# Kernel optimization log

Hardware: AMD Instinct MI355X
Metric: run time of the kernel (lower is better)

## Reference

```python
import math
import jax, jax.numpy as jnp
from jax import lax
import numpy as np

D_MODEL = 1024
BATCH = 2
SEQ = 8192
DEPTH = 2

GRID_W = 64
CTX_LEN = 256
SSM_WIDTH = 3 * D_MODEL // 8
SSM_GROUP = 16
SSM_GROUPS = SSM_WIDTH // SSM_GROUP
SSM_STATE = 64
FNET_WIDTH = D_MODEL // 4
FNET_GROUPS = 4
FNET_GROUP = FNET_WIDTH // FNET_GROUPS
HEAD_DIM = 64
NA_WIDTH = 3 * D_MODEL // 8
NA_HEADS = NA_WIDTH // HEAD_DIM
IN_WIDTH = SSM_WIDTH + FNET_WIDTH + 3 * NA_WIDTH
NA_ROWS_MAX = 8
NA_COLS = 16
RPB_ROWS = 2 * NA_ROWS_MAX - 1
RPB_COLS = 2 * NA_COLS - 1
ROPE_BASE = 10000.0
D_FF = -(-8 * D_MODEL // (3 * 256)) * 256
EPS = 1e-6


def rmsnorm(x, g):
    x32 = x.astype(jnp.float32)
    y = x32 * lax.rsqrt(jnp.mean(x32 * x32, axis=-1, keepdims=True) + EPS)
    return (y * g.astype(jnp.float32)).astype(x.dtype)


def modulate(x, shift, scale):
    return x * (1 + scale) + shift


def axial_rope(x, row, col):
    half = HEAD_DIM // 2
    quarter = half // 2
    freqs = ROPE_BASE ** (-jnp.arange(quarter, dtype=jnp.float32) / quarter)

    def rot(xs, pos):
        ang = pos.astype(jnp.float32)[:, None] * freqs
        cos = jnp.cos(ang)[None, :, None, :]
        sin = jnp.sin(ang)[None, :, None, :]
        x1, x2 = xs[..., :quarter], xs[..., quarter:]
        return jnp.concatenate([x1 * cos - x2 * sin, x2 * cos + x1 * sin], axis=-1)

    x32 = x.astype(jnp.float32)
    return jnp.concatenate([rot(x32[..., :half], row), rot(x32[..., half:], col)], axis=-1).astype(x.dtype)


def ssm_discretise(a_re, a_im, log_dt, b_re, b_im):
    lam = lax.complex(a_re.astype(jnp.float32), a_im.astype(jnp.float32))
    dt = jnp.exp(log_dt.astype(jnp.float32))[:, None]
    lam_bar = jnp.exp(lam * dt)
    bmat = lax.complex(b_re.astype(jnp.float32), b_im.astype(jnp.float32))
    b_bar = ((lam_bar - 1) / lam)[..., None] * bmat
    return lam_bar, b_bar


def ssm_scan(lam_bar, bu, h0, reverse):
    if h0 is not None:
        edge = -1 if reverse else 0
        bu = bu.at[:, edge].add(lam_bar * h0)
    a = jnp.broadcast_to(lam_bar, bu.shape)

    def combine(e1, e2):
        a1, b1 = e1
        a2, b2 = e2
        return a1 * a2, a2 * b1 + b2

    _, h = lax.associative_scan(combine, (a, bu), axis=1, reverse=reverse)
    return h


def s5_mixer(u, uc, a_re, a_im, log_dt, b_re, b_im, c_re, c_im, d_skip, w_glu, need_ctx_out):
    B, L, _ = u.shape
    Lc = uc.shape[1]
    u32 = u.astype(jnp.float32)
    uc32 = uc.astype(jnp.float32)
    ug = u32.reshape(B, L, SSM_GROUPS, SSM_GROUP).astype(jnp.complex64)
    ucg = uc32.reshape(B, Lc, SSM_GROUPS, SSM_GROUP).astype(jnp.complex64)
    dsk = d_skip.astype(jnp.float32)
    y = u32 * dsk
    yc = uc32 * dsk if need_ctx_out else None
    for direction in range(2):
        rev = direction == 1
        lam_bar, b_bar = ssm_discretise(a_re[direction], a_im[direction], log_dt[direction],
                                        b_re[direction], b_im[direction])
        cmat = lax.complex(c_re[direction].astype(jnp.float32), c_im[direction].astype(jnp.float32))
        hc = ssm_scan(lam_bar, jnp.einsum('gph,blgh->blgp', b_bar, ucg), None, rev)
        h0 = hc[:, 0] if rev else hc[:, -1]
        h = ssm_scan(lam_bar, jnp.einsum('gph,blgh->blgp', b_bar, ug), h0, rev)
        y = y + jnp.einsum('ghp,blgp->blgh', cmat, h).real.reshape(B, L, SSM_WIDTH)
        if need_ctx_out:
            yc = yc + jnp.einsum('ghp,blgp->blgh', cmat, hc).real.reshape(B, Lc, SSM_WIDTH)

    def glu(z):
        z = jax.nn.gelu(z).astype(u.dtype)
        return z * jax.nn.sigmoid(z @ w_glu)

    return glu(y), (glu(yc) if need_ctx_out else None)


def fnet_mixer(f, w_fourier):
    B, L, _ = f.shape
    fg = f.astype(jnp.float32).reshape(B, L, FNET_GROUPS, FNET_GROUP)
    mixed = jnp.fft.fft2(fg, axes=(1, 3), norm="ortho").real.reshape(B, L, FNET_WIDTH)
    return mixed.astype(f.dtype) @ w_fourier


def na_latent(q, k, v, kc, vc, rpb):
    B, L, H, d = q.shape
    R = L // GRID_W
    wr = min(NA_ROWS_MAX, R)
    nwin = wr * NA_COLS
    qg = q.reshape(B, R, GRID_W, H, d)
    kg = k.reshape(B, R, GRID_W, H, d)
    vg = v.reshape(B, R, GRID_W, H, d)
    cols = jnp.arange(GRID_W)
    col_start = jnp.clip(cols - NA_COLS // 2, 0, GRID_W - NA_COLS)
    col_idx = col_start[:, None] + jnp.arange(NA_COLS)
    dc = col_idx - cols[:, None] + (NA_COLS - 1)
    scale = d ** -0.5

    def row_block(args):
        r, q_row = args
        rs = jnp.clip(r - wr // 2, 0, R - wr)
        k_rows = lax.dynamic_slice_in_dim(kg, rs, wr, axis=1)
        v_rows = lax.dynamic_slice_in_dim(vg, rs, wr, axis=1)
        k_win = k_rows[:, :, col_idx]
        v_win = v_rows[:, :, col_idx]
        dr = rs + jnp.arange(wr) - r + (NA_ROWS_MAX - 1)
        bias = rpb[:, dr[:, None, None], dc[None]]
        bias = jnp.transpose(bias, (0, 2, 1, 3)).astype(jnp.float32)
        s_win = jnp.einsum('bqhd,bwqkhd->bhqwk', q_row, k_win).astype(jnp.float32) * scale + bias[None]
        s_win = s_win.reshape(B, H, GRID_W, nwin)
        s_ctx = jnp.einsum('bqhd,bchd->bhqc', q_row, kc).astype(jnp.float32) * scale
        p = jax.nn.softmax(jnp.concatenate([s_win, s_ctx], axis=-1), axis=-1).astype(q.dtype)
        p_win = p[..., :nwin].reshape(B, H, GRID_W, wr, NA_COLS)
        p_ctx = p[..., nwin:]
        return (jnp.einsum('bhqwk,bwqkhd->bqhd', p_win, v_win)
                + jnp.einsum('bhqc,bchd->bqhd', p_ctx, vc))

    o = lax.map(row_block, (jnp.arange(R), jnp.moveaxis(qg, 1, 0)))
    return jnp.moveaxis(o, 0, 1).reshape(B, L, H * d)


def na_context(qc, kc, vc):
    B, Lc, H, d = qc.shape
    s = jnp.einsum('bqhd,bkhd->bhqk', qc, kc).astype(jnp.float32) * d ** -0.5
    p = jax.nn.softmax(s, axis=-1).astype(qc.dtype)
    return jnp.einsum('bhqk,bkhd->bqhd', p, vc).reshape(B, Lc, H * d)


def swiglu(h, w_gate, w_up, w_down):
    return (jax.nn.silu(h @ w_gate) * (h @ w_up)) @ w_down


def trunk_layer(x, xc, c, c_ctx, row, col, w_mod, b_mod, g_pre_mix, g_post_mix, w_in,
                ssm_a_re, ssm_a_im, ssm_log_dt, ssm_b_re, ssm_b_im, ssm_c_re, ssm_c_im, ssm_d, w_glu,
                w_fourier, na_rpb, w_out, g_pre_ffn, g_post_ffn, w_ffn_gate, w_ffn_up, w_ffn_down, last):
    B, L, _ = x.shape
    Lc = xc.shape[1]
    mod = (jax.nn.silu(c) @ w_mod + b_mod)[:, None, :]
    mod_c = jax.nn.silu(c_ctx) @ w_mod + b_mod
    sh1, sc1, g1, sh2, sc2, g2 = jnp.split(mod, 6, axis=-1)
    sh1c, sc1c, g1c, sh2c, sc2c, g2c = jnp.split(mod_c, 6, axis=-1)

    h = modulate(rmsnorm(x, g_pre_mix), sh1, sc1) @ w_in
    hc = modulate(rmsnorm(xc, g_pre_mix), sh1c, sc1c) @ w_in
    splits = list(np.cumsum([SSM_WIDTH, FNET_WIDTH, NA_WIDTH, NA_WIDTH]))
    u, f, q, k, v = jnp.split(h, splits, axis=-1)
    uc, fc, qc, kc, vc = jnp.split(hc, splits, axis=-1)

    y_ssm, yc_ssm = s5_mixer(u, uc, ssm_a_re, ssm_a_im, ssm_log_dt, ssm_b_re, ssm_b_im,
                             ssm_c_re, ssm_c_im, ssm_d, w_glu, not last)
    y_fft = fnet_mixer(f, w_fourier)
    q = axial_rope(q.reshape(B, L, NA_HEADS, HEAD_DIM), row, col)
    k = axial_rope(k.reshape(B, L, NA_HEADS, HEAD_DIM), row, col)
    v = v.reshape(B, L, NA_HEADS, HEAD_DIM)
    kc = kc.reshape(B, Lc, NA_HEADS, HEAD_DIM)
    vc = vc.reshape(B, Lc, NA_HEADS, HEAD_DIM)
    y_na = na_latent(q, k, v, kc, vc, na_rpb)
    o = jnp.concatenate([y_ssm, y_fft, y_na], axis=-1) @ w_out
    x = x + g1 * rmsnorm(o, g_post_mix)
    if not last:
        y_fft_c = fnet_mixer(fc, w_fourier)
        y_na_c = na_context(qc.reshape(B, Lc, NA_HEADS, HEAD_DIM), kc, vc)
        oc = jnp.concatenate([yc_ssm, y_fft_c, y_na_c], axis=-1) @ w_out
        xc = xc + g1c * rmsnorm(oc, g_post_mix)

    x = x + g2 * rmsnorm(swiglu(modulate(rmsnorm(x, g_pre_ffn), sh2, sc2), w_ffn_gate, w_ffn_up, w_ffn_down), g_post_ffn)
    if not last:
        xc = xc + g2c * rmsnorm(swiglu(modulate(rmsnorm(xc, g_pre_ffn), sh2c, sc2c), w_ffn_gate, w_ffn_up, w_ffn_down), g_post_ffn)
    else:
        xc = None
    return x, xc


def setup_inputs(seed: int = 0) -> dict:
    key = jax.random.key(seed)
    ks = jax.random.split(key, 26)
    f32 = jnp.float32

    def nrm(k, shape, scale):
        return jax.random.normal(k, shape, f32) * scale

    G, P, Hc = SSM_GROUPS, SSM_STATE, SSM_GROUP
    n_idx = jnp.arange(P, dtype=f32)
    return {
        "x": nrm(ks[0], (BATCH, SEQ, D_MODEL), 1.0),
        "c": nrm(ks[1], (BATCH, D_MODEL), 1.0),
        "ctx": nrm(ks[2], (BATCH, CTX_LEN, D_MODEL), 1.0),
        "c_ctx": nrm(ks[3], (D_MODEL,), 1.0),
        "w_mod": nrm(ks[4], (DEPTH, D_MODEL, 6 * D_MODEL), D_MODEL ** -0.5),
        "b_mod": nrm(ks[5], (DEPTH, 6 * D_MODEL), 0.01),
        "g_pre_mix": 1.0 + nrm(ks[6], (DEPTH, D_MODEL), 0.1),
        "g_post_mix": 1.0 + nrm(ks[7], (DEPTH, D_MODEL), 0.1),
        "w_in": nrm(ks[8], (DEPTH, D_MODEL, IN_WIDTH), D_MODEL ** -0.5),
        "ssm_a_re": -0.5 + nrm(ks[9], (DEPTH, 2, G, P), 0.01),
        "ssm_a_im": math.pi * n_idx + nrm(ks[10], (DEPTH, 2, G, P), 0.01),
        "ssm_log_dt": jax.random.uniform(ks[11], (DEPTH, 2, G), f32, math.log(1e-3), math.log(1e-1)),
        "ssm_b_re": nrm(ks[12], (DEPTH, 2, G, P, Hc), (2 * Hc) ** -0.5),
        "ssm_b_im": nrm(ks[13], (DEPTH, 2, G, P, Hc), (2 * Hc) ** -0.5),
        "ssm_c_re": nrm(ks[14], (DEPTH, 2, G, Hc, P), (2 * P) ** -0.5),
        "ssm_c_im": nrm(ks[15], (DEPTH, 2, G, Hc, P), (2 * P) ** -0.5),
        "ssm_d": nrm(ks[16], (DEPTH, SSM_WIDTH), 1.0),
        "w_glu": nrm(ks[17], (DEPTH, SSM_WIDTH, SSM_WIDTH), SSM_WIDTH ** -0.5),
        "w_fourier": nrm(ks[18], (DEPTH, FNET_WIDTH, FNET_WIDTH), FNET_WIDTH ** -0.5),
        "na_rpb": nrm(ks[19], (DEPTH, NA_HEADS, RPB_ROWS, RPB_COLS), 0.02),
        "w_out": nrm(ks[20], (DEPTH, D_MODEL, D_MODEL), D_MODEL ** -0.5),
        "g_pre_ffn": 1.0 + nrm(ks[21], (DEPTH, D_MODEL), 0.1),
        "g_post_ffn": 1.0 + nrm(ks[22], (DEPTH, D_MODEL), 0.1),
        "w_ffn_gate": nrm(ks[23], (DEPTH, D_MODEL, D_FF), D_MODEL ** -0.5),
        "w_ffn_up": nrm(ks[24], (DEPTH, D_MODEL, D_FF), D_MODEL ** -0.5),
        "w_ffn_down": nrm(ks[25], (DEPTH, D_FF, D_MODEL), D_FF ** -0.5),
    }


def reference(x, c, ctx, c_ctx, w_mod, b_mod, g_pre_mix, g_post_mix, w_in,
              ssm_a_re, ssm_a_im, ssm_log_dt, ssm_b_re, ssm_b_im, ssm_c_re, ssm_c_im, ssm_d, w_glu,
              w_fourier, na_rpb, w_out, g_pre_ffn, g_post_ffn, w_ffn_gate, w_ffn_up, w_ffn_down):
    L = x.shape[1]
    t = jnp.arange(L)
    row = t // GRID_W
    col = t % GRID_W
# ... rest of the reference not shown
```

## Files before the change

kernel.hip:

```cpp
#include <hip/hip_runtime.h>
#include <hip/hip_bf16.h>
#include <hip/hip_cooperative_groups.h>
#include <cstdio>
#include <cstdint>
namespace cg = cooperative_groups;

#ifndef MK_MULTI
#define MK_MULTI 0
#endif

typedef __attribute__((ext_vector_type(8))) short bf16x8;
typedef __attribute__((ext_vector_type(4))) float f32x4;
typedef __attribute__((ext_vector_type(16))) float f32x16;
typedef unsigned short u16;

#define DEV __device__ __forceinline__


constexpr int DM = 1024, SEQ = 8192, LCX = 256;
constexpr int NLAT = 2 * SEQ, NCTX = 2 * LCX, MR = NLAT + NCTX;
constexpr int INW = 1792, DFF = 2816;
constexpr int TCH = 32, NCH = MR / TCH;
constexpr int NPH = 22;
constexpr float EPS = 1e-6f;

constexpr size_t al256(size_t x) { return (x + 255) & ~(size_t)255; }
constexpr size_t O_wt_in = 0;
constexpr size_t O_wt_out = O_wt_in + al256((size_t)INW * DM * 2);
constexpr size_t O_wt_glu = O_wt_out + al256((size_t)DM * DM * 2);
constexpr size_t O_wt_gu = O_wt_glu + al256((size_t)384 * 384 * 2);
constexpr size_t O_wt_dn = O_wt_gu + al256((size_t)2 * DFF * DM * 2);
constexpr size_t O_A_out = O_wt_dn + al256((size_t)DM * DFF * 2);
constexpr size_t O_A_end = O_A_out + al256((size_t)24 * 512 * 768 * 2);
constexpr size_t O_D128 = O_A_end + al256((size_t)24 * 256 * 512 * 2);
constexpr size_t O_D256 = O_D128 + al256(256 * 128 * 2);
constexpr size_t O_Tmat = O_D256 + al256(512 * 256 * 2);
constexpr size_t O_MWt = O_Tmat + al256((size_t)128 * 128 * 128 * 2);
constexpr size_t O_lamT = O_MWt + al256(256 * 512 * 2);
constexpr size_t O_Ktau = O_lamT + al256(2 * 24 * 64 * 2 * 4);
constexpr size_t O_mod = O_Ktau + al256((size_t)24 * 63 * 256 * 4);
constexpr size_t O_abuf = O_mod + al256(2 * 3 * 6144 * 4);
constexpr size_t O_xctx = O_abuf + al256((size_t)MR * DM * 2);
constexpr size_t O_bar = O_xctx + al256((size_t)NCTX * DM * 4);
constexpr size_t O_R = O_bar + al256(16384);
constexpr size_t O_ycat = O_R;
constexpr size_t O_UB = O_ycat + al256((size_t)MR * DM * 2);
constexpr size_t O_fbuf = O_UB + al256((size_t)24 * NCH * 768 * 2);
constexpr size_t O_qbuf = O_fbuf + al256((size_t)MR * 256 * 2);
constexpr size_t O_kbuf = O_qbuf + al256((size_t)MR * 384 * 2);
constexpr size_t O_vT = O_kbuf + al256((size_t)MR * 384 * 2);
constexpr size_t O_vTc = O_vT + al256((size_t)2 * 384 * SEQ * 2);
constexpr size_t O_E = O_vTc + al256((size_t)2 * 384 * LCX * 2);
constexpr size_t O_A1 = O_E + al256((size_t)24 * NCH * 256 * 4);
constexpr size_t O_Gbuf = O_A1 + al256((size_t)2 * 128 * 128 * 256 * 2);
constexpr size_t O_Rend = O_Gbuf + al256((size_t)MR * 512 * 2);
constexpr size_t O_zbuf = O_qbuf;
constexpr size_t O_hidden = O_R;
constexpr size_t O_obuf = O_R + al256((size_t)MR * DFF * 2);
constexpr size_t O_obuf_end = O_obuf + al256((size_t)MR * DM * 2);
constexpr size_t WS_NEED = O_Rend > O_obuf_end ? O_Rend : O_obuf_end;

struct Params {
  const float *x, *c, *ctx, *c_ctx, *w_mod, *b_mod, *g_pre_mix, *g_post_mix, *w_in;
  const float *a_re, *a_im, *log_dt, *b_re, *b_im, *c_re, *c_im, *ssm_d, *w_glu, *w_fourier, *rpb, *w_out;
  const float *g_pre_ffn, *g_post_ffn, *w_gate, *w_up, *w_down;
  float* out;
  char* ws;
  DEV u16* wt_in() const { return (u16*)(ws + O_wt_in); }
  DEV u16* wt_out() const { return (u16*)(ws + O_wt_out); }
  DEV u16* wt_glu() const { return (u16*)(ws + O_wt_glu); }
  DEV u16* wt_gu() const { return (u16*)(ws + O_wt_gu); }
  DEV u16* wt_dn() const { return (u16*)(ws + O_wt_dn); }
  DEV u16* A_out() const { return (u16*)(ws + O_A_out); }
  DEV u16* A_end() const { return (u16*)(ws + O_A_end); }
  DEV u16* D128() const { return (u16*)(ws + O_D128); }
  DEV u16* D256() const { return (u16*)(ws + O_D256); }
  DEV u16* Tmat() const { return (u16*)(ws + O_Tmat); }
  DEV u16* MWt() const { return (u16*)(ws + O_MWt); }
  DEV u16* abuf() const { return (u16*)(ws + O_abuf); }
  DEV u16* UB() const { return (u16*)(ws + O_UB); }
  DEV u16* fbuf() const { return (u16*)(ws + O_fbuf); }
  DEV u16* qbuf() const { return (u16*)(ws + O_qbuf); }
  DEV u16* kbuf() const { return (u16*)(ws + O_kbuf); }
  DEV u16* vT() const { return (u16*)(ws + O_vT); }
  DEV u16* vTc() const { return (u16*)(ws + O_vTc); }
  DEV u16* zbuf() const { return (u16*)(ws + O_zbuf); }
  DEV u16* A1() const { return (u16*)(ws + O_A1); }
  DEV u16* Gbuf() const { return (u16*)(ws + O_Gbuf); }
  DEV u16* ycat() const { return (u16*)(ws + O_ycat); }
  DEV u16* obuf() const { return (u16*)(ws + O_obuf); }
  DEV u16* hidden() const { return (u16*)(ws + O_hidden); }
  DEV float* lamT() const { return (float*)(ws + O_lamT); }
  DEV float* mod() const { return (float*)(ws + O_mod); }
  DEV float* xctx() const { return (float*)(ws + O_xctx); }
  DEV float* E() const { return (float*)(ws + O_E); }
  DEV float* Ktau() const { return (float*)(ws + O_Ktau); }
};

DEV int g_tid() { int t = threadIdx.x; asm volatile("" : "+v"(t)); return t; }
DEV u16 f2bf(float f) { unsigned u = __float_as_uint(f); u += 0x7fffu + ((u >> 16) & 1u); return (u16)(u >> 16); }
DEV float bf2f(u16 h) { return __uint_as_float(((unsigned)h) << 16); }
DEV unsigned pack2(float a, float b) { return (unsigned)f2bf(a) | ((unsigned)f2bf(b) << 16); }
DEV void store_bf4(u16* p, float a, float b, float c, float d) { uint2 v; v.x = pack2(a, b); v.y = pack2(c, d); *(uint2*)p = v; }
DEV float wave_sum(float v) {
#pragma unroll
  for (int o = 32; o >= 1; o >>= 1) v += __shfl_xor(v, o);
  return v;
}
DEV float hw_sin_rev(float r) { return __builtin_amdgcn_sinf(r); }
DEV float hw_cos_rev(float r) { return __builtin_amdgcn_cosf(r); }

template <int BMODE, class Epi>
DEV void gemm_tile(const u16* A, int lda, const u16* B, int ldb, int K, int n0, int m0, int mmax, char* smem,
                   const Epi& epi) {
  const int tid = g_tid(), lane = tid & 63, w = tid >> 6;
  const int wn = w & 1, wm = w >> 1;
  f32x16 acc[2][2];
#pragma unroll
  for (int i = 0; i < 2; ++i)
#pragma unroll
    for (int j = 0; j < 2; ++j)
#pragma unroll
      for (int r = 0; r < 16; ++r) acc[i][j][r] = 0.f;
  uint4 ra[4], rb[4];
  auto gload = [&](int k0) {
#pragma unroll
    for (int i = 0; i < 4; ++i) {
      int id = tid + 256 * i;
      int r = id >> 3, ch = id & 7;
      ra[i] = *(const uint4*)(A + (size_t)(n0 + r) * lda + k0 + ch * 8);
      if (BMODE == 0) {
        int m = m0 + r;
        m = m < mmax ? m : mmax - 1;
        rb[i] = *(const uint4*)(B + (size_t)m * ldb + k0 + ch * 8);
      } else if (BMODE == 2) {
        int k = k0 + ch * 8;
        rb[i] = *(const uint4*)(B + ((size_t)(k >> 4) * MR + (m0 + r)) * 16 + (k & 15));
      } else {
        int kk = id >> 4, nch = id & 15;
        rb[i] = *(const uint4*)(B + (size_t)(k0 + kk) * ldb + m0 + nch * 8);
      }
    }
  };
  auto sstore = [&](int buf) {
    char* sa = smem + buf * 32768;
    char* sb = sa + 16384;
#pragma unroll
    for (int i = 0; i < 4; ++i) {
      int id = tid + 256 * i;
      int r = id >> 3, ch = id & 7;
      *(uint4*)(sa + r * 128 + ((ch ^ (r & 7)) << 4)) = ra[i];
      if (BMODE != 1) {
        *(uint4*)(sb + r * 128 + ((ch ^ (r & 7)) << 4)) = rb[i];
      } else {
        int kk = id >> 4, nch = id & 15;
#pragma unroll
        for (int e = 0; e < 8; ++e) {
          unsigned wd = (e >> 1) == 0 ? rb[i].x : (e >> 1) == 1 ? rb[i].y : (e >> 1) == 2 ? rb[i].z : rb[i].w;
          u16 v = (u16)((e & 1) ? (wd >> 16) : (wd & 0xffffu));
          int n = nch * 8 + e;
          *(u16*)(sb + n * 128 + ((((kk >> 3) ^ (n & 7)) << 4) + (kk & 7) * 2)) = v;
        }
      }
    }
  };
  const int nk = K >> 6;
  gload(0);
  sstore(0);
  __syncthreads();
  for (int kt = 0; kt < nk; ++kt) {
    if (kt + 1 < nk) gload((kt + 1) << 6);
    const char* sa = smem + (kt & 1) * 32768;
    const char* sb = sa + 16384;
#pragma unroll
    for (int ks = 0; ks < 4; ++ks) {
      bf16x8 af[2], bfr[2];
      const int ch = ks * 2 + (lane >> 5);
#pragma unroll
      for (int i = 0; i < 2; ++i) {
        int row = wn * 64 + i * 32 + (lane & 31);
        af[i] = *(const bf16x8*)(sa + row * 128 + ((ch ^ (row & 7)) << 4));
      }
#pragma unroll
      for (int j = 0; j < 2; ++j) {
        int row = wm * 64 + j * 32 + (lane & 31);
        bfr[j] = *(const bf16x8*)(sb + row * 128 + ((ch ^ (row & 7)) << 4));
      }
#pragma unroll
      for (int i = 0; i < 2; ++i)
#pragma unroll
        for (int j = 0; j < 2; ++j)
          acc[i][j] = __builtin_amdgcn_mfma_f32_32x32x16_bf16(af[i], bfr[j], acc[i][j], 0, 0, 0);
    }
    if (kt + 1 < nk) sstore((kt + 1) & 1);
    __syncthreads();
  }
  epi(acc, n0 + wn * 64, m0 + wm * 64, lane);
}

typedef __attribute__((ext_vector_type(4))) unsigned u32x4;
#define BIG_GLOAD(S, K0)                                                       \
  S##a0 = *(const u32x4*)(ga + (K0));                                          \
  S##a1 = *(const u32x4*)(ga + (size_t)64 * lda + (K0));                       \
  S##a2 = *(const u32x4*)(ga + (size_t)128 * lda + (K0));                      \
  S##a3 = *(const u32x4*)(ga + (size_t)192 * lda + (K0));                      \
  S##b0 = *(const u32x4*)(gb + (K0));                                          \
  S##b1 = *(const u32x4*)(gb + (size_t)64 * ldb + (K0));                       \
  if (NJ >= 3) S##b2 = *(const u32x4*)(gb + (size_t)128 * ldb + (K0));         \
  if (NJ == 4) S##b3 = *(const u32x4*)(gb + (size_t)192 * ldb + (K0));
#define BIG_SSTORE(S, BUF)                                                     \
  *(u32x4*)(smem + (BUF) * 32768 + soff) = S##a0;                              \
  *(u32x4*)(smem + (BUF) * 32768 + soff + 4096) = S##a1;                       \
  *(u32x4*)(smem + (BUF) * 32768 + soff + 8192) = S##a2;                       \
  *(u32x4*)(smem + (BUF) * 32768 + soff + 12288) = S##a3;                      \
  *(u32x4*)(smem + (BUF) * 32768 + 16384 + soff) = S##b0;                      \
  *(u32x4*)(smem + (BUF) * 32768 + 16384 + soff + 4096) = S##b1;               \
  if (NJ >= 3) *(u32x4*)(smem + (BUF) * 32768 + 16384 + soff + 8192) = S##b2;  \
  if (NJ == 4) *(u32x4*)(smem + (BUF) * 32768 + 16384 + soff + 12288) = S##b3;
template <int NJ, class Epi>
DEV void gemm_big(const u16* A, int lda, const u16* B, int ldb, int K, int n0, int m0, char* smem, const Epi& epi) {
  const int tid = g_tid(), lane = tid & 63, w = tid >> 6;
  const int wn = w & 1, wm = w >> 1;
  f32x16 acc[4][NJ];
#pragma unroll
  for (int i = 0; i < 4; ++i)
#pragma unroll
    for (int j = 0; j < NJ; ++j)
#pragma unroll
      for (int r = 0; r < 16; ++r) acc[i][j][r] = 0.f;
  u32x4 pa0, pa1, pa2, pa3, pb0, pb1, pb2, pb3, qa0, qa1, qa2, qa3, qb0, qb1, qb2, qb3;
  pb2 = pb3 = qb2 = qb3 = u32x4{0u, 0u, 0u, 0u};
  const int lrow = tid >> 2, lch = tid & 3;
  const u16* ga = A + (size_t)(n0 + lrow) * lda + lch * 8;
  const u16* gb = B + (size_t)(m0 + lrow) * ldb + lch * 8;
  const int soff = lrow * 64 + ((lch ^ ((lrow >> 2) & 3)) << 4);
  const int frow = lane & 31, fhi = lane >> 5;
  const int sw = (frow >> 2) & 3;
  const unsigned lds0 = (unsigned)(uintptr_t)((__attribute__((address_space(3))) char*)smem);
  const unsigned aA0 = lds0 + (wn * 128 + frow) * 64 + (((0 + fhi) ^ sw) << 4);
  const unsigned aA1 = lds0 + (wn * 128 + frow) * 64 + (((2 + fhi) ^ sw) << 4);
  const unsigned aB0 = lds0 + 16384 + (wm * 32 * NJ + frow) * 64 + (((0 + fhi) ^ sw) << 4);
  const unsigned aB1 = lds0 + 16384 + (wm * 32 * NJ + frow) * 64 + (((2 + fhi) ^ sw) << 4);
#define DSR(dst, addr, OFF) asm volatile("ds_read_b128 %0, %1 offset:%2" : "=v"(dst) : "v"(addr), "n"(OFF))
#define BIG_LOADF(F, AA, AB, BUF)                                   \
  DSR(F##a0, AA, (BUF) * 32768);                                     \
  DSR(F##a1, AA, (BUF) * 32768 + 2048);                              \
  DSR(F##a2, AA, (BUF) * 32768 + 4096);                              \
  DSR(F##a3, AA, (BUF) * 32768 + 6144);                              \
  DSR(F##b0, AB, (BUF) * 32768);                                     \
  DSR(F##b1, AB, (BUF) * 32768 + 2048);                              \
  if (NJ >= 3) DSR(F##b2, AB, (BUF) * 32768 + 4096);                 \
  if (NJ == 4) DSR(F##b3, AB, (BUF) * 32768 + 6144);
#define BIG_WAITF(N, F)                                                                                       \
  asm volatile("s_waitcnt lgkmcnt(%8)"                                                                       \
               : "+v"(F##a0), "+v"(F##a1), "+v"(F##a2), "+v"(F##a3), "+v"(F##b0), "+v"(F##b1), "+v"(F##b2), "+v"(F##b3) \
               : "n"(N));
#define BIG_MFMA(F)                                                                                           \
  acc[0][0] = __builtin_amdgcn_mfma_f32_32x32x16_bf16(F##a0, F##b0, acc[0][0], 0, 0, 0);                        \
  acc[0][1] = __builtin_amdgcn_mfma_f32_32x32x16_bf16(F##a0, F##b1, acc[0][1], 0, 0, 0);                        \
  if (NJ >= 3) acc[0][NJ >= 3 ? 2 : 0] = __builtin_amdgcn_mfma_f32_32x32x16_bf16(F##a0, F##b2, acc[0][NJ >= 3 ? 2 : 0], 0, 0, 0); \
  if (NJ == 4) acc[0][NJ - 1] = __builtin_amdgcn_mfma_f32_32x32x16_bf16(F##a0, F##b3, acc[0][NJ - 1], 0, 0, 0);  \
  acc[1][0] = __builtin_amdgcn_mfma_f32_32x32x16_bf16(F##a1, F##b0, acc[1][0], 0, 0, 0);                        \
  acc[1][1] = __builtin_amdgcn_mfma_f32_32x32x16_bf16(F##a1, F##b1, acc[1][1], 0, 0, 0);                        \
  if (NJ >= 3) acc[1][NJ >= 3 ? 2 : 0] = __builtin_amdgcn_mfma_f32_32x32x16_bf16(F##a1, F##b2, acc[1][NJ >= 3 ? 2 : 0], 0, 0, 0); \
  if (NJ == 4) acc[1][NJ - 1] = __builtin_amdgcn_mfma_f32_32x32x16_bf16(F##a1, F##b3, acc[1][NJ - 1], 0, 0, 0);  \
  acc[2][0] = __builtin_amdgcn_mfma_f32_32x32x16_bf16(F##a2, F##b0, acc[2][0], 0, 0, 0);                        \
  acc[2][1] = __builtin_amdgcn_mfma_f32_32x32x16_bf16(F##a2, F##b1, acc[2][1], 0, 0, 0);                        \
  if (NJ >= 3) acc[2][NJ >= 3 ? 2 : 0] = __builtin_amdgcn_mfma_f32_32x32x16_bf16(F##a2, F##b2, acc[2][NJ >= 3 ? 2 : 0], 0, 0, 0); \
  if (NJ == 4) acc[2][NJ - 1] = __builtin_amdgcn_mfma_f32_32x32x16_bf16(F##a2, F##b3, acc[2][NJ - 1], 0, 0, 0);  \
  acc[3][0] = __builtin_amdgcn_mfma_f32_32x32x16_bf16(F##a3, F##b0, acc[3][0], 0, 0, 0);                        \
  acc[3][1] = __builtin_amdgcn_mfma_f32_32x32x16_bf16(F##a3, F##b1, acc[3][1], 0, 0, 0);                        \
  if (NJ >= 3) acc[3][NJ >= 3 ? 2 : 0] = __builtin_amdgcn_mfma_f32_32x32x16_bf16(F##a3, F##b2, acc[3][NJ >= 3 ? 2 : 0], 0, 0, 0); \
  if (NJ == 4) acc[3][NJ - 1] = __builtin_amdgcn_mfma_f32_32x32x16_bf16(F##a3, F##b3, acc[3][NJ - 1], 0, 0, 0);
#define BIG_COMPUTE(BUF)                 \
  BIG_LOADF(f, aA0, aB0, BUF)            \
  BIG_LOADF(h, aA1, aB1, BUF)            \
  BIG_WAITF(NJ + 4, f)                   \
  BIG_MFMA(f)                            \
  BIG_WAITF(0, h)                        \
  BIG_MFMA(h)
  bf16x8 fa0, fa1, fa2, fa3, fb0, fb1, fb2, fb3, ha0, ha1, ha2, ha3, hb0, hb1, hb2, hb3;
  fb2 = fb3 = hb2 = hb3 = bf16x8{0, 0, 0, 0, 0, 0, 0, 0};
  const int nk = K >> 5;
  const int klast = K - 32;
  BIG_GLOAD(p, 0)
  BIG_GLOAD(q, 32)
  BIG_SSTORE(p, 0)
  __syncthreads();
  for (int kt = 0; kt < nk; kt += 2) {
    {
      int k0 = (kt + 2) << 5;
      k0 = k0 > klast ? klast : k0;
      BIG_GLOAD(p, k0)
    }
    BIG_COMPUTE(0)
    BIG_SSTORE(q, 1)
    __syncthreads();
    {
      int k0 = (kt + 3) << 5;
      k0 = k0 > klast ? klast : k0;
      BIG_GLOAD(q, k0)
    }
    BIG_COMPUTE(1)
    BIG_SSTORE(p, 0)
    __syncthreads();
  }
  epi(acc, n0 + wn * 128, m0 + wm * 32 * NJ, lane);
}


template <int NJ, class Epi>
DEV void big_gemm_phase(const u16* A, int lda, const u16* B, int ldb, int K, int NF, int G, int bid, int nblk, char* smem,
                        const Epi& epi) {
  constexpr int TT = 64 * NJ;
  const int NT = MR / TT;
  if (nblk == 256) {
    const int xcd = bid & 7, slot = bid >> 3;
    const int rem = NT % 8;
    const int TPX = NT / 8 + (xcd < rem ? 1 : 0);
    const int t0 = xcd * (NT / 8) + (xcd < rem ? xcd : rem);
    for (int j = slot; j < NF * TPX; j += 32) {
      int f = (j / (G * TPX)) * G + j % G;
      int t = t0 + (j / G) % TPX;
      gemm_big<NJ>(A, lda, B, ldb, K, f * 256, t * TT, smem, epi);
    }
  } else {
    for (int job = bid; job < NF * NT; job += nblk) gemm_big<NJ>(A, lda, B, ldb, K, (job % NF) * 256, (job / NF) * TT, smem, epi);
  }
}

template <int NI, int NJ, class F>
DEV void for_quads(f32x16 (&acc)[NI][NJ], int nW, int mW, int lane, F f) {
#pragma unroll
  for (int i = 0; i < NI; ++i)
#pragma unroll
    for (int j = 0; j < NJ; ++j)
#pragma unroll
      for (int q = 0; q < 4; ++q) {
        int nf = nW + i * 32 + 8 * q + 4 * (lane >> 5);
        int m = mW + j * 32 + (lane & 31);
        f(nf, m, acc[i][j][4 * q], acc[i][j][4 * q + 1], acc[i][j][4 * q + 2], acc[i][j][4 * q + 3]);
      }
}

struct EpiInproj {
  const Params& P;
  template <int NI, int NJ>
  DEV void operator()(f32x16 (&acc)[NI][NJ], int nW, int mW, int lane) const {
    const int hi = lane >> 5;
#pragma unroll
    for (int i = 0; i < NI; ++i) {
      const int nt = nW + i * 32;
#pragma unroll
// ... 450 lines not shown
      int v = tid >> 5, c2 = tid & 31;
      float s = P.b_mod[layer * 6144 + cb * 32 + c2];
      for (int q = 0; q < 8; ++q) s += red[(q * 3 + v) * 32 + c2];
      P.mod()[(layer * 3 + v) * 6144 + cb * 32 + c2] = s;
    }
    __syncthreads();
    return;
  }
  job -= CONST_MOD;
  if (job < CONST_D128) {
#pragma unroll
    for (int i = 0; i < 8; ++i) {
      int idx = job * 2048 + tid + 256 * i;
      int row = idx >> 7, r = idx & 127;
      int k1 = row >> 1, ri = row & 1;
      float fr = (float)((k1 * r) & 127) * (1.f / 128.f);
      P.D128()[idx] = f2bf(ri ? -hw_sin_rev(fr) : hw_cos_rev(fr));
    }
    return;
  }
  job -= CONST_D128;
  if (job < CONST_D256) {
#pragma unroll
    for (int i = 0; i < 8; ++i) {
      int idx = job * 2048 + tid + 256 * i;
      int row = idx >> 8, l = idx & 255;
      int k = row >> 1, ri = row & 1;
      float fr = (float)((k * l) & 255) * (1.f / 256.f);
      P.D256()[idx] = f2bf(ri ? -hw_sin_rev(fr) : hw_cos_rev(fr));
    }
    return;
  }
  job -= CONST_D256;
  {
#pragma unroll
    for (int i = 0; i < 8; ++i) {
      int idx = job * 2048 + tid + 256 * i;
      int k1 = idx >> 14, row = (idx >> 7) & 127, col = idx & 127;
      int k2 = row >> 1, ri = row & 1, cc = col >> 1, rj = col & 1;
      float fr = (float)((cc * (k1 + 128 * k2)) & 8191) * (1.f / 8192.f);
      float cs = hw_cos_rev(fr), sn = hw_sin_rev(fr);
      float v = (ri == rj) ? cs : (ri == 0 ? sn : -sn);
      P.Tmat()[idx] = f2bf(v);
    }
  }
}

DEV float4 ld4(const float* p) { return *(const float4*)p; }
DEV float4 ldbf4(const u16* p) {
  uint2 v = *(const uint2*)p;
  return make_float4(bf2f((u16)(v.x & 0xffff)), bf2f((u16)(v.x >> 16)), bf2f((u16)(v.y & 0xffff)), bf2f((u16)(v.y >> 16)));
}
DEV float sq4(float4 v) { return v.x * v.x + v.y * v.y + v.z * v.z + v.w * v.w; }

constexpr int NR = 4;
DEV void rowop(const Params& P, int kind, int layer, int m0, int lane) {
  const bool last = layer == 1;
  if (kind == 2 && last && m0 >= NLAT) return;
  const int mi = m0 < NLAT ? (m0 >> 13) : 2;
  float* resid = m0 < NLAT ? P.out + (size_t)m0 * DM : P.xctx() + (size_t)(m0 - NLAT) * DM;
  const float* xin;
  if (kind == 0 || (kind == 1 && layer == 0))
    xin = m0 < NLAT ? P.x + (size_t)m0 * DM : P.ctx + (size_t)(m0 - NLAT) * DM;
  else
    xin = resid;
  const float* modv = P.mod() + (size_t)(layer * 3 + mi) * 6144;
  float4 v[NR][4];
#pragma unroll
  for (int r = 0; r < NR; ++r)
#pragma unroll
    for (int i = 0; i < 4; ++i) v[r][i] = ld4(xin + (size_t)r * DM + i * 256 + lane * 4);
  if (kind != 0) {
    const float* gpost = (kind == 1 ? P.g_post_mix : P.g_post_ffn) + layer * DM;
    const float* gate = modv + (kind == 1 ? 2048 : 5120);
    float4 o[NR][4];
    float ss[NR];
#pragma unroll
    for (int r = 0; r < NR; ++r) {
      ss[r] = 0.f;
#pragma unroll
      for (int i = 0; i < 4; ++i) {
        o[r][i] = ldbf4(P.obuf() + (size_t)(m0 + r) * DM + i * 256 + lane * 4);
        ss[r] += sq4(o[r][i]);
      }
    }
    float rinv[NR];
#pragma unroll
    for (int r = 0; r < NR; ++r) rinv[r] = rsqrtf(wave_sum(ss[r]) * (1.f / DM) + EPS);
#pragma unroll
    for (int i = 0; i < 4; ++i) {
      float4 gp = ld4(gpost + i * 256 + lane * 4), gt = ld4(gate + i * 256 + lane * 4);
#pragma unroll
      for (int r = 0; r < NR; ++r) {
        v[r][i].x += gt.x * (o[r][i].x * rinv[r] * gp.x);
        v[r][i].y += gt.y * (o[r][i].y * rinv[r] * gp.y);
        v[r][i].z += gt.z * (o[r][i].z * rinv[r] * gp.z);
        v[r][i].w += gt.w * (o[r][i].w * rinv[r] * gp.w);
      }
    }
    float* dst = (kind == 2 && last) ? P.out + (size_t)m0 * DM : resid;
#pragma unroll
    for (int r = 0; r < NR; ++r)
#pragma unroll
      for (int i = 0; i < 4; ++i) *(float4*)(dst + (size_t)r * DM + i * 256 + lane * 4) = v[r][i];
    if (kind == 2 && last) return;
  }
  const int la = kind == 2 ? layer + 1 : layer;
  const float* gpre = (kind == 1 ? P.g_pre_ffn : P.g_pre_mix) + la * DM;
  const float* mv = P.mod() + (size_t)(la * 3 + mi) * 6144;
  const float* sh = mv + (kind == 1 ? 3072 : 0);
  const float* sc = mv + (kind == 1 ? 4096 : 1024);
  float rinv2[NR];
#pragma unroll
  for (int r = 0; r < NR; ++r) {
    float ss = 0.f;
#pragma unroll
    for (int i = 0; i < 4; ++i) ss += sq4(v[r][i]);
    rinv2[r] = rsqrtf(wave_sum(ss) * (1.f / DM) + EPS);
  }
#pragma unroll
  for (int i = 0; i < 4; ++i) {
    int col = i * 256 + lane * 4;
    float4 gp = ld4(gpre + col), s1 = ld4(sc + col), s0 = ld4(sh + col);
#pragma unroll
    for (int r = 0; r < NR; ++r)
      store_bf4(P.abuf() + (size_t)(m0 + r) * DM + col, v[r][i].x * rinv2[r] * gp.x * (1.f + s1.x) + s0.x,
                v[r][i].y * rinv2[r] * gp.y * (1.f + s1.y) + s0.y, v[r][i].z * rinv2[r] * gp.z * (1.f + s1.z) + s0.z,
                v[r][i].w * rinv2[r] * gp.w * (1.f + s1.w) + s0.w);
  }
}

DEV void attn_wave(const Params& P, int layer, bool isctx, int b, int h, int r, int cgp, int lane) {
  const int qi = lane & 15, g = lane >> 4;
  int mq, c = 0, cs = 0, cb = 0, rs = 0;
  if (!isctx) {
    c = cgp * 16 + qi;
    mq = b * SEQ + r * 64 + c;
    cs = c - 8;
    cs = cs < 0 ? 0 : (cs > 48 ? 48 : cs);
    cb = cgp == 0 ? 0 : (cgp == 1 ? 8 : (cgp == 2 ? 24 : 32));
    rs = r - 4;
    rs = rs < 0 ? 0 : (rs > 120 ? 120 : rs);
  } else {
    mq = NLAT + b * LCX + cgp * 16 + qi;
  }
  const u16* qp = P.qbuf() + (size_t)mq * 384 + h * 64 + g * 8;
  const bf16x8 qf0 = *(const bf16x8*)qp, qf1 = *(const bf16x8*)(qp + 32);
  f32x4 o[4];
#pragma unroll
  for (int d = 0; d < 4; ++d) o[d] = f32x4{0.f, 0.f, 0.f, 0.f};
  float mrun = -1e30f, lrun = 0.f;
  const float* rp = P.rpb + (size_t)(layer * 6 + h) * 465;
  const int nblk = isctx ? 8 : 16;
  for (int kb = 0; kb < nblk; ++kb) {
    const bool win = (!isctx) && kb < 8;
    size_t krow0;
    const u16* vbase;
    int vld;
    if (win) {
      int tok0 = (rs + kb) * 64 + cb;
      krow0 = (size_t)b * SEQ + tok0;
      vbase = P.vT() + ((size_t)(b * 384 + h * 64)) * SEQ + tok0;
      vld = SEQ;
    } else {
      int kc = (isctx ? kb : kb - 8) * 32;
      krow0 = (size_t)NLAT + b * LCX + kc;
      vbase = P.vTc() + ((size_t)(b * 384 + h * 64)) * LCX + kc;
      vld = LCX;
    }
    f32x4 s[2];
#pragma unroll
    for (int t = 0; t < 2; ++t) {
      const u16* kp = P.kbuf() + (krow0 + t * 16 + qi) * 384 + h * 64 + g * 8;
      bf16x8 k0 = *(const bf16x8*)kp, k1 = *(const bf16x8*)(kp + 32);
      f32x4 z = {0.f, 0.f, 0.f, 0.f};
      z = __builtin_amdgcn_mfma_f32_16x16x32_bf16(k0, qf0, z, 0, 0, 0);
      s[t] = __builtin_amdgcn_mfma_f32_16x16x32_bf16(k1, qf1, z, 0, 0, 0);
    }
    if (win) {
      const int dr = rs + kb - r + 7;
#pragma unroll
      for (int t = 0; t < 2; ++t)
#pragma unroll
        for (int i = 0; i < 4; ++i) {
          int keycol = cb + t * 16 + g * 4 + i;
          bool valid = keycol >= cs && keycol < cs + 16;
          int dc = keycol - c + 15;
          dc = dc < 0 ? 0 : (dc > 30 ? 30 : dc);
          float bias = rp[dr * 31 + dc];
          s[t][i] = valid ? s[t][i] + bias : -1e30f;
        }
    }
    float mx = fmaxf(fmaxf(fmaxf(s[0][0], s[0][1]), fmaxf(s[0][2], s[0][3])),
                     fmaxf(fmaxf(s[1][0], s[1][1]), fmaxf(s[1][2], s[1][3])));
    mx = fmaxf(mx, __shfl_xor(mx, 16));
    mx = fmaxf(mx, __shfl_xor(mx, 32));
    const float mnew = fmaxf(mrun, mx);
    const float alpha = __expf(mrun - mnew);
    mrun = mnew;
    float p[8], psum = 0.f;
#pragma unroll
    for (int t = 0; t < 2; ++t)
#pragma unroll
      for (int i = 0; i < 4; ++i) {
        p[t * 4 + i] = __expf(s[t][i] - mnew);
        psum += p[t * 4 + i];
      }
    lrun = lrun * alpha + psum;
    bf16x8 pf;
#pragma unroll
    for (int e = 0; e < 8; ++e) pf[e] = (short)f2bf(p[e]);
#pragma unroll
    for (int d = 0; d < 4; ++d) {
      o[d] *= alpha;
      const u16* vp = vbase + (size_t)(d * 16 + qi) * vld + g * 4;
      uint2 v0 = *(const uint2*)vp, v1 = *(const uint2*)(vp + 16);
      union { uint4 u; bf16x8 v; } cv;
      cv.u = make_uint4(v0.x, v0.y, v1.x, v1.y);
      o[d] = __builtin_amdgcn_mfma_f32_16x16x32_bf16(cv.v, pf, o[d], 0, 0, 0);
    }
  }
  float l = lrun + __shfl_xor(lrun, 16);
  l += __shfl_xor(l, 32);
  const float inv = 1.f / l;
#pragma unroll
  for (int d = 0; d < 4; ++d)
    store_bf4(P.ycat() + (size_t)mq * DM + 640 + h * 64 + d * 16 + g * 4, o[d][0] * inv, o[d][1] * inv, o[d][2] * inv,
              o[d][3] * inv);
}

DEV void carry_wave(const Params& P, int wjob, int lane) {
  const int pg = wjob & 7;
  int combo = wjob >> 3;
  const int g = combo % 24;
  combo /= 24;
  const int dir = combo & 1, b = combo >> 1;
  const int p = pg * 8 + (lane & 7), seg = lane >> 3;
  const float lr = P.lamT()[((dir * 24 + g) * 64 + p) * 2], li = P.lamT()[((dir * 24 + g) * 64 + p) * 2 + 1];
  auto chunk_of = [&](int n) {
    if (n < 8) return 512 + b * 8 + (dir ? 7 - n : n);
    int c = n - 8;
    return b * 256 + (dir ? 255 - c : c);
  };
  float cr = 0.f, ci = 0.f;
#pragma unroll 1
  for (int bt = 0; bt < 3; ++bt) {
    float2 e[11];
#pragma unroll
    for (int i = 0; i < 11; ++i) {
      size_t row = (size_t)(g * NCH + chunk_of(seg * 33 + bt * 11 + i));
      e[i] = *(const float2*)(P.E() + row * 256 + dir * 128 + p * 2);
    }
#pragma unroll
    for (int i = 0; i < 11; ++i) {
      float nr = lr * cr - li * ci + e[i].x, ni = lr * ci + li * cr + e[i].y;
      cr = nr;
      ci = ni;
    }
  }
  float sr = lr, si = li;
#pragma unroll
  for (int k = 0; k < 5; ++k) {
    float t = sr * sr - si * si;
    si = 2.f * sr * si;
    sr = t;
  }
  const float l33r = sr * lr - si * li, l33i = sr * li + si * lr;
  float stR = 0.f, stI = 0.f;
#pragma unroll
  for (int k = 1; k < 8; ++k) {
    int src = (lane - 8) & 63;
    float pr_ = __shfl(stR, src), pi_ = __shfl(stI, src), er = __shfl(cr, src), ei = __shfl(ci, src);
    if (seg == k) {
      stR = l33r * pr_ - l33i * pi_ + er;
      stI = l33r * pi_ + l33i * pr_ + ei;
    }
  }
  cr = stR;
  ci = stI;
#pragma unroll 1
  for (int bt = 0; bt < 3; ++bt) {
    float2 e[11];
#pragma unroll
    for (int i = 0; i < 11; ++i) {
      size_t row = (size_t)(g * NCH + chunk_of(seg * 33 + bt * 11 + i));
      e[i] = *(const float2*)(P.E() + row * 256 + dir * 128 + p * 2);
    }
#pragma unroll
    for (int i = 0; i < 11; ++i) {
      size_t row = (size_t)(g * NCH + chunk_of(seg * 33 + bt * 11 + i));
      *(unsigned*)(P.UB() + row * 768 + 512 + dir * 128 + p * 2) = pack2(cr, ci);
      float nr = lr * cr - li * ci + e[i].x, ni = lr * ci + li * cr + e[i].y;
      cr = nr;
      ci = ni;
    }
  }
}

DEV void run_phase(const Params& P, int ph, int bid, int nblk, char* smem) {
  const int lane = g_tid() & 63, w = g_tid() >> 6;
  if (ph == 0) {
    for (int job = bid; job < CONST_N + PREP_N; job += nblk) {
      if (job < CONST_N) const_job(P, job, smem);
      else prep_job(P, 0, job - CONST_N, smem);
    }
    return;
  }
  if (ph == 1) {
    for (int job = bid; job < MR / 16 + EXPAND_N; job += nblk) {
      if (job < MR / 16) rowop(P, 0, 0, (job * 4 + w) * NR, lane);
      else expand_job(P, job - MR / 16);
    }
    return;
  }
  const int layer = (ph - 2) / 10, sub = (ph - 2) % 10;
  switch (sub) {
    case 0: {
      EpiInproj epi{P};
      big_gemm_phase<2>(P.wt_in(), DM, P.abuf(), DM, DM, 7, 7, bid, nblk, smem, epi);
      if (layer == 1)
        for (int job = bid; job < EXPAND_N; job += nblk) expand_job(P, job);
    } break;
    case 1: {
      const int J0 = 1536, J1 = J0 + 48, J2 = J1 + 240, J3 = J2 + 512, J4 = J3 + 16;
      for (int job = bid; job < J4; job += nblk) {
        if (job < J0) {
          int r = job & 127, bh = job >> 7;
          attn_wave(P, layer, false, bh / 6, bh % 6, r, w, lane);
        } else if (job < J1) {
          int j = job - J0;
          int qb = j & 3, bh = j >> 2;
          attn_wave(P, layer, true, bh / 6, bh % 6, 0, qb * 4 + w, lane);
        } else if (job < J2) {
          int j = job - J1;
          int g = j / 10, t = j % 10;
          EpiSsmEnd epi{P.E() + (size_t)g * NCH * 256};
          gemm_tile<0>(P.A_end() + (size_t)g * 256 * 512, 512, P.UB() + (size_t)g * NCH * 768, 768, 512, (t & 1) * 128,
                           (t >> 1) * 128, NCH, smem, epi);
        } else if (job < J3) {
          int j = job - J2;
          int b = j >> 8, t = j & 255;
          EpiFnetA epi{P.A1() + (size_t)b * 128 * 128 * 256};
          gemm_tile<1>(P.D128(), 128, P.fbuf() + (size_t)b * SEQ * 256, 64 * 256, 128, (t & 1) * 128, (t >> 1) * 128,
                          64 * 256, smem, epi);
        } else {
          int j = job - J3;
          int b = j >> 3, t = j & 7;
          EpiFnetCtx epi{P.Gbuf() + (size_t)(NLAT + b * LCX) * 512};
          gemm_tile<1>(P.D256(), 256, P.fbuf() + (size_t)(NLAT + b * LCX) * 256, 256, 256, (t & 3) * 128, (t >> 2) * 128,
                          256, smem, epi);
        }
      }
    } break;
    case 2: {
      for (int job = bid; job < 192; job += nblk) carry_wave(P, job * 4 + w, lane);
    } break;
    case 3: {
      for (int job = bid; job < 480 + 512; job += nblk) {
        if (job < 480) {
          int g = job / 20, t = job % 20;
          EpiSsmOut epi{P.zbuf(), g};
          gemm_tile<0>(P.A_out() + (size_t)g * 512 * 768, 768, P.UB() + (size_t)g * NCH * 768, 768, 768, (t & 3) * 128,
                       (t >> 2) * 128, NCH, smem, epi);
        } else {
          int j = job - 480;
          int bk = j >> 1, t = j & 1;
          int k1 = bk & 127, b = bk >> 7;
          EpiFnetC epi{P.Gbuf() + (size_t)(b * SEQ + k1) * 512};
          gemm_tile<1>(P.Tmat() + (size_t)k1 * 128 * 128, 128, P.A1() + (size_t)bk * 128 * 256, 256, 128, 0, t * 128, 256,
                       smem, epi);
        }
      }
    } break;
// ... 148 lines not shown
```

Measured before the change: 2.735 ms.

## Software-pipeline GEMM tile loads and prefetch K/V blocks in neighbourhood attention

The generic GEMM tile loop is restructured into a two-stage unrolled pipeline. Global loads for tile k+2 are issued before the compute on tile k, and LDS fragment reads use inline ds_read_b128 with staged lgkmcnt waits so the MFMAs can start before all fragments arrive. The neighbourhood-attention kernel now prefetches the K and V fragments of the next key block into registers while it works on the current block. Both changes aim to hide global and LDS latency, at the cost of more VGPRs (which may lower occupancy) and some redundant clamped loads at the loop tail.

Measured after the change: 2.579 ms. -5.7%, faster.

```diff
diff --git a/kernel.hip b/kernel.hip
--- a/kernel.hip
+++ b/kernel.hip
@@ -13,6 +13,7 @@
 typedef __attribute__((ext_vector_type(4))) float f32x4;
 typedef __attribute__((ext_vector_type(16))) float f32x16;
 typedef unsigned short u16;
+typedef __attribute__((ext_vector_type(4))) unsigned u32x4;
 
 #define DEV __device__ __forceinline__
 
@@ -122,83 +123,95 @@
     for (int j = 0; j < 2; ++j)
 #pragma unroll
       for (int r = 0; r < 16; ++r) acc[i][j][r] = 0.f;
-  uint4 ra[4], rb[4];
-  auto gload = [&](int k0) {
-#pragma unroll
-    for (int i = 0; i < 4; ++i) {
-      int id = tid + 256 * i;
-      int r = id >> 3, ch = id & 7;
-      ra[i] = *(const uint4*)(A + (size_t)(n0 + r) * lda + k0 + ch * 8);
-      if (BMODE == 0) {
-        int m = m0 + r;
-        m = m < mmax ? m : mmax - 1;
-        rb[i] = *(const uint4*)(B + (size_t)m * ldb + k0 + ch * 8);
-      } else if (BMODE == 2) {
-        int k = k0 + ch * 8;
-        rb[i] = *(const uint4*)(B + ((size_t)(k >> 4) * MR + (m0 + r)) * 16 + (k & 15));
-      } else {
-        int kk = id >> 4, nch = id & 15;
-        rb[i] = *(const uint4*)(B + (size_t)(k0 + kk) * ldb + m0 + nch * 8);
-      }
-    }
-  };
-  auto sstore = [&](int buf) {
-    char* sa = smem + buf * 32768;
-    char* sb = sa + 16384;
-#pragma unroll
-    for (int i = 0; i < 4; ++i) {
-      int id = tid + 256 * i;
-      int r = id >> 3, ch = id & 7;
-      *(uint4*)(sa + r * 128 + ((ch ^ (r & 7)) << 4)) = ra[i];
-      if (BMODE != 1) {
-        *(uint4*)(sb + r * 128 + ((ch ^ (r & 7)) << 4)) = rb[i];
-      } else {
-        int kk = id >> 4, nch = id & 15;
-#pragma unroll
-        for (int e = 0; e < 8; ++e) {
-          unsigned wd = (e >> 1) == 0 ? rb[i].x : (e >> 1) == 1 ? rb[i].y : (e >> 1) == 2 ? rb[i].z : rb[i].w;
-          u16 v = (u16)((e & 1) ? (wd >> 16) : (wd & 0xffffu));
-          int n = nch * 8 + e;
-          *(u16*)(sb + n * 128 + ((((kk >> 3) ^ (n & 7)) << 4) + (kk & 7) * 2)) = v;
-        }
-      }
-    }
-  };
+#define GT_GL1(S, I, K0)                                                                                  \
+  {                                                                                                        \
+    const int id = tid + 256 * (I);                                                                        \
+    const int r = id >> 3, ch = id & 7;                                                                    \
+    S##a##I = *(const u32x4*)(A + (size_t)(n0 + r) * lda + (K0) + ch * 8);                                 \
+    if (BMODE == 0) {                                                                                      \
+      int m = m0 + r;                                                                                      \
+      m = m < mmax ? m : mmax - 1;                                                                         \
+      S##b##I = *(const u32x4*)(B + (size_t)m * ldb + (K0) + ch * 8);                                      \
+    } else if (BMODE == 2) {                                                                               \
+      const int k = (K0) + ch * 8;                                                                         \
+      S##b##I = *(const u32x4*)(B + ((size_t)(k >> 4) * MR + (m0 + r)) * 16 + (k & 15));                   \
+    } else {                                                                                               \
+      const int kk = id >> 4, nch = id & 15;                                                               \
+      S##b##I = *(const u32x4*)(B + (size_t)((K0) + kk) * ldb + m0 + nch * 8);                             \
+    }                                                                                                      \
+  }
+#define GT_GLOAD(S, K0) GT_GL1(S, 0, K0) GT_GL1(S, 1, K0) GT_GL1(S, 2, K0) GT_GL1(S, 3, K0)
+#define GT_SS1(S, I, BUF)                                                                                 \
+  {                                                                                                        \
+    char* sa = smem + (BUF) * 32768;                                                                       \
+    char* sb = sa + 16384;                                                                                 \
+    const int id = tid + 256 * (I);                                                                        \
+    const int r = id >> 3, ch = id & 7;                                                                    \
+    *(u32x4*)(sa + r * 128 + ((ch ^ (r & 7)) << 4)) = S##a##I;                                             \
+    if (BMODE != 1) {                                                                                      \
+      *(u32x4*)(sb + r * 128 + ((ch ^ (r & 7)) << 4)) = S##b##I;                                           \
+    } else {                                                                                               \
+      const int kk = id >> 4, nch = id & 15;                                                               \
+      _Pragma("unroll") for (int e = 0; e < 8; ++e) {                                                      \
+        unsigned wd = S##b##I[e >> 1];                                                                     \
+        u16 v = (u16)((e & 1) ? (wd >> 16) : (wd & 0xffffu));                                              \
+        int n = nch * 8 + e;                                                                               \
+        *(u16*)(sb + n * 128 + ((((kk >> 3) ^ (n & 7)) << 4) + (kk & 7) * 2)) = v;                         \
+      }                                                                                                    \
+    }                                                                                                      \
+  }
+#define GT_SSTORE(S, BUF) GT_SS1(S, 0, BUF) GT_SS1(S, 1, BUF) GT_SS1(S, 2, BUF) GT_SS1(S, 3, BUF)
+  u32x4 pa0, pa1, pa2, pa3, pb0, pb1, pb2, pb3, qa0, qa1, qa2, qa3, qb0, qb1, qb2, qb3;
+  const unsigned lds0 = (unsigned)(uintptr_t)((__attribute__((address_space(3))) char*)smem);
+  const int frow = lane & 31, fhi = lane >> 5, fsw = lane & 7;
+  const unsigned rA = lds0 + (wn * 64 + frow) * 128, rB = lds0 + 16384 + (wm * 64 + frow) * 128;
+  const unsigned aA0 = rA + (((0 + fhi) ^ fsw) << 4), aA1 = rA + (((2 + fhi) ^ fsw) << 4);
+  const unsigned aA2 = rA + (((4 + fhi) ^ fsw) << 4), aA3 = rA + (((6 + fhi) ^ fsw) << 4);
+  const unsigned aB0 = rB + (((0 + fhi) ^ fsw) << 4), aB1 = rB + (((2 + fhi) ^ fsw) << 4);
+  const unsigned aB2 = rB + (((4 + fhi) ^ fsw) << 4), aB3 = rB + (((6 + fhi) ^ fsw) << 4);
+  bf16x8 x0a0, x0a1, x0b0, x0b1, x1a0, x1a1, x1b0, x1b1, x2a0, x2a1, x2b0, x2b1, x3a0, x3a1, x3b0, x3b1;
+#define GT_DSR(dst, addr, OFF) asm volatile("ds_read_b128 %0, %1 offset:%2" : "=v"(dst) : "v"(addr), "n"(OFF))
+#define GT_LOADKS(KS, BUF)                        \
+  GT_DSR(x##KS##a0, aA##KS, (BUF) * 32768);        \
+  GT_DSR(x##KS##a1, aA##KS, (BUF) * 32768 + 4096); \
+  GT_DSR(x##KS##b0, aB##KS, (BUF) * 32768);        \
+  GT_DSR(x##KS##b1, aB##KS, (BUF) * 32768 + 4096);
+#define GT_MMAKS(KS, N)                                                                                         \
+  asm volatile("s_waitcnt lgkmcnt(%4)" : "+v"(x##KS##a0), "+v"(x##KS##a1), "+v"(x##KS##b0), "+v"(x##KS##b1) : "n"(N)); \
+  acc[0][0] = __builtin_amdgcn_mfma_f32_32x32x16_bf16(x##KS##a0, x##KS##b0, acc[0][0], 0, 0, 0);                 \
+  acc[0][1] = __builtin_amdgcn_mfma_f32_32x32x16_bf16(x##KS##a0, x##KS##b1, acc[0][1], 0, 0, 0);                 \
+  acc[1][0] = __builtin_amdgcn_mfma_f32_32x32x16_bf16(x##KS##a1, x##KS##b0, acc[1][0], 0, 0, 0);                 \
+  acc[1][1] = __builtin_amdgcn_mfma_f32_32x32x16_bf16(x##KS##a1, x##KS##b1, acc[1][1], 0, 0, 0);
+#define GT_COMPUTE(BUF)                                                               \
+  GT_LOADKS(0, BUF) GT_LOADKS(1, BUF) GT_LOADKS(2, BUF) GT_LOADKS(3, BUF)              \
+  GT_MMAKS(0, 12) GT_MMAKS(1, 8) GT_MMAKS(2, 4) GT_MMAKS(3, 0)
   const int nk = K >> 6;
-  gload(0);
-  sstore(0);
+  const int klast = K - 64;
+  GT_GLOAD(p, 0)
+  GT_GLOAD(q, 64)
+  GT_SSTORE(p, 0)
   __syncthreads();
-  for (int kt = 0; kt < nk; ++kt) {
-    if (kt + 1 < nk) gload((kt + 1) << 6);
-    const char* sa = smem + (kt & 1) * 32768;
-    const char* sb = sa + 16384;
-#pragma unroll
-    for (int ks = 0; ks < 4; ++ks) {
-      bf16x8 af[2], bfr[2];
-      const int ch = ks * 2 + (lane >> 5);
-#pragma unroll
-      for (int i = 0; i < 2; ++i) {
-        int row = wn * 64 + i * 32 + (lane & 31);
-        af[i] = *(const bf16x8*)(sa + row * 128 + ((ch ^ (row & 7)) << 4));
-      }
-#pragma unroll
-      for (int j = 0; j < 2; ++j) {
-        int row = wm * 64 + j * 32 + (lane & 31);
-        bfr[j] = *(const bf16x8*)(sb + row * 128 + ((ch ^ (row & 7)) << 4));
-      }
-#pragma unroll
-      for (int i = 0; i < 2; ++i)
-#pragma unroll
-        for (int j = 0; j < 2; ++j)
-          acc[i][j] = __builtin_amdgcn_mfma_f32_32x32x16_bf16(af[i], bfr[j], acc[i][j], 0, 0, 0);
-    }
-    if (kt + 1 < nk) sstore((kt + 1) & 1);
+  for (int kt = 0; kt < nk; kt += 2) {
+    {
+      int k0 = (kt + 2) << 6;
+      k0 = k0 > klast ? klast : k0;
+      GT_GLOAD(p, k0)
+    }
+    GT_COMPUTE(0)
+    GT_SSTORE(q, 1)
     __syncthreads();
+    {
+      int k0 = (kt + 3) << 6;
+      k0 = k0 > klast ? klast : k0;
+      GT_GLOAD(q, k0)
+    }
+    GT_COMPUTE(1)
+    GT_SSTORE(p, 0)
+    __syncthreads();
   }
   epi(acc, n0 + wn * 64, m0 + wm * 64, lane);
 }
 
-typedef __attribute__((ext_vector_type(4))) unsigned u32x4;
 #define BIG_GLOAD(S, K0)                                                       \
   S##a0 = *(const u32x4*)(ga + (K0));                                          \
   S##a1 = *(const u32x4*)(ga + (size_t)64 * lda + (K0));                       \
@@ -955,7 +968,12 @@
   float mrun = -1e30f, lrun = 0.f;
   const float* rp = P.rpb + (size_t)(layer * 6 + h) * 465;
   const int nblk = isctx ? 8 : 16;
-  for (int kb = 0; kb < nblk; ++kb) {
+  struct KV {
+    bf16x8 k00, k01, k10, k11;
+    uint2 v0a, v0b, v1a, v1b, v2a, v2b, v3a, v3b;
+  };
+  auto loadkv = [&](KV& x, int kb) {
+    kb = kb < nblk ? kb : nblk - 1;
     const bool win = (!isctx) && kb < 8;
     size_t krow0;
     const u16* vbase;
@@ -971,14 +989,37 @@
       vbase = P.vTc() + ((size_t)(b * 384 + h * 64)) * LCX + kc;
       vld = LCX;
     }
+    const u16* kp0 = P.kbuf() + (krow0 + qi) * 384 + h * 64 + g * 8;
+    const u16* kp1 = kp0 + 16 * 384;
+    x.k00 = *(const bf16x8*)kp0;
+    x.k01 = *(const bf16x8*)(kp0 + 32);
+    x.k10 = *(const bf16x8*)kp1;
+    x.k11 = *(const bf16x8*)(kp1 + 32);
+    const u16* vp = vbase + (size_t)qi * vld + g * 4;
+    x.v0a = *(const uint2*)vp;
+    x.v0b = *(const uint2*)(vp + 16);
+    x.v1a = *(const uint2*)(vp + (size_t)16 * vld);
+    x.v1b = *(const uint2*)(vp + (size_t)16 * vld + 16);
+    x.v2a = *(const uint2*)(vp + (size_t)32 * vld);
+    x.v2b = *(const uint2*)(vp + (size_t)32 * vld + 16);
+    x.v3a = *(const uint2*)(vp + (size_t)48 * vld);
+    x.v3b = *(const uint2*)(vp + (size_t)48 * vld + 16);
+  };
+  auto pvmma = [&](f32x4& od, uint2 va, uint2 vb, bf16x8 pf) {
+    union { uint4 u; bf16x8 v; } cv;
+    cv.u = make_uint4(va.x, va.y, vb.x, vb.y);
+    od = __builtin_amdgcn_mfma_f32_16x16x32_bf16(cv.v, pf, od, 0, 0, 0);
+  };
+  auto step = [&](const KV& x, int kb) {
+    const bool win = (!isctx) && kb < 8;
     f32x4 s[2];
-#pragma unroll
-    for (int t = 0; t < 2; ++t) {
-      const u16* kp = P.kbuf() + (krow0 + t * 16 + qi) * 384 + h * 64 + g * 8;
-      bf16x8 k0 = *(const bf16x8*)kp, k1 = *(const bf16x8*)(kp + 32);
+    {
       f32x4 z = {0.f, 0.f, 0.f, 0.f};
-      z = __builtin_amdgcn_mfma_f32_16x16x32_bf16(k0, qf0, z, 0, 0, 0);
-      s[t] = __builtin_amdgcn_mfma_f32_16x16x32_bf16(k1, qf1, z, 0, 0, 0);
+      z = __builtin_amdgcn_mfma_f32_16x16x32_bf16(x.k00, qf0, z, 0, 0, 0);
+      s[0] = __builtin_amdgcn_mfma_f32_16x16x32_bf16(x.k01, qf1, z, 0, 0, 0);
+      f32x4 z2 = {0.f, 0.f, 0.f, 0.f};
+      z2 = __builtin_amdgcn_mfma_f32_16x16x32_bf16(x.k10, qf0, z2, 0, 0, 0);
+      s[1] = __builtin_amdgcn_mfma_f32_16x16x32_bf16(x.k11, qf1, z2, 0, 0, 0);
     }
     if (win) {
       const int dr = rs + kb - r + 7;
@@ -1014,14 +1055,19 @@
 #pragma unroll
     for (int e = 0; e < 8; ++e) pf[e] = (short)f2bf(p[e]);
 #pragma unroll
-    for (int d = 0; d < 4; ++d) {
-      o[d] *= alpha;
-      const u16* vp = vbase + (size_t)(d * 16 + qi) * vld + g * 4;
-      uint2 v0 = *(const uint2*)vp, v1 = *(const uint2*)(vp + 16);
-      union { uint4 u; bf16x8 v; } cv;
-      cv.u = make_uint4(v0.x, v0.y, v1.x, v1.y);
-      o[d] = __builtin_amdgcn_mfma_f32_16x16x32_bf16(cv.v, pf, o[d], 0, 0, 0);
-    }
+    for (int d = 0; d < 4; ++d) o[d] *= alpha;
+    pvmma(o[0], x.v0a, x.v0b, pf);
+    pvmma(o[1], x.v1a, x.v1b, pf);
+    pvmma(o[2], x.v2a, x.v2b, pf);
+    pvmma(o[3], x.v3a, x.v3b, pf);
+  };
+  KV ka, kb2;
+  loadkv(ka, 0);
+  for (int kb = 0; kb < nblk; kb += 2) {
+    loadkv(kb2, kb + 1);
+    step(ka, kb);
+    loadkv(ka, kb + 2);
+    step(kb2, kb + 1);
   }
   float l = lrun + __shfl_xor(lrun, 16);
   l += __shfl_xor(l, 32);
```
